# Kernel tuning notes

Hardware: AMD Instinct MI355X
Metric: run time of the kernel (lower is better)

Reference implementation:

```python
import math
import jax
import jax.numpy as jnp
from jax import lax
import numpy as np

D_MODEL = 1024
BATCH = 32
SEQ = 2048
DEPTH = 2

CTX_LEN = 256
GRID_W = 64

GLA_HEADS = 6
GLA_DK = 32
GLA_DV = 64
GLA_GATE_RANK = 16
GLA_TAU = 16.0
GLA_CHUNK = 64
NAT_HEADS = 4
NAT_DH = 64
NAT_WIN_R = 8
NAT_WIN_C = 16
RW_HEADS = 6
RW_DH = 64
RW_DECAY_RANK = 64
RW_A_RANK = 64
RW_GATE_RANK = 128
RW_GN_EPS = 64e-5
RW_DECAY_SCALE = math.exp(-0.5)

ROPE_BASE = 10000.0
LN_EPS = 1e-5

GLA_QK = GLA_HEADS * GLA_DK
GLA_V = GLA_HEADS * GLA_DV
NAT_W = NAT_HEADS * NAT_DH
RW_W = RW_HEADS * RW_DH
MIX_WIDTH = GLA_V + NAT_W + RW_W
FFN_HIDDEN = ((8 * D_MODEL + 3 * 256 - 1) // (3 * 256)) * 256

GLA_SIZES = (GLA_QK, GLA_QK, GLA_V, GLA_V, 2 * GLA_GATE_RANK)
NAT_SIZES = (NAT_W, NAT_W, NAT_W)
RW_SIZES = (RW_W, RW_W, RW_W, 2 * RW_DECAY_RANK, 2 * RW_A_RANK, RW_GATE_RANK)
GLA_COLS = 2 * GLA_QK + 2 * GLA_V + 2 * GLA_GATE_RANK
NAT_COLS = 3 * NAT_W
RW_COLS = 3 * RW_W + 2 * RW_DECAY_RANK + 2 * RW_A_RANK + RW_GATE_RANK
IN_COLS = GLA_COLS + NAT_COLS + RW_COLS


def split_cols(t, sizes):
    return jnp.split(t, [int(s) for s in np.cumsum(sizes)[:-1]], axis=-1)


def layer_norm(x, w, b):
    xf = x.astype(jnp.float32)
    mu = jnp.mean(xf, axis=-1, keepdims=True)
    var = jnp.mean(jnp.square(xf - mu), axis=-1, keepdims=True)
    return (xf - mu) * lax.rsqrt(var + LN_EPS) * w.astype(jnp.float32) + b.astype(jnp.float32)


def rms_norm(x, w):
    xf = x.astype(jnp.float32)
    return xf * lax.rsqrt(jnp.mean(jnp.square(xf), axis=-1, keepdims=True) + LN_EPS) * w.astype(jnp.float32)


def group_norm_heads(x, w, b):
    xf = x.astype(jnp.float32)
    mu = jnp.mean(xf, axis=-1, keepdims=True)
    var = jnp.mean(jnp.square(xf - mu), axis=-1, keepdims=True)
    y = (xf - mu) * lax.rsqrt(var + RW_GN_EPS)
    return y * w.reshape(RW_HEADS, RW_DH).astype(jnp.float32) + b.reshape(RW_HEADS, RW_DH).astype(jnp.float32)


def ada_modulation(cvec, w_mod, b_mod):
    m = jax.nn.silu(cvec) @ w_mod + b_mod
    return jnp.split(m, 6, axis=-1)


def axial_rope_tables(n_tok, dim):
    t = jnp.arange(n_tok, dtype=jnp.int32)
    row = (t // GRID_W).astype(jnp.float32)
    col = (t % GRID_W).astype(jnp.float32)
    n_freq = dim // 4
    inv = ROPE_BASE ** (-jnp.arange(n_freq, dtype=jnp.float32) / n_freq)
    ang = jnp.concatenate([row[:, None] * inv, col[:, None] * inv], axis=-1)
    return jnp.cos(ang), jnp.sin(ang)


def apply_rope(x, cos, sin):
    xf = x.astype(jnp.float32)
    x1, x2 = xf[..., 0::2], xf[..., 1::2]
    c, s = cos[:, None, :], sin[:, None, :]
    return jnp.stack([x1 * c - x2 * s, x1 * s + x2 * c], axis=-1).reshape(x.shape)


def gla_chunked(q, k, v, logd, s0, with_out=True):
    B, H, L, DK = q.shape
    DV = v.shape[-1]
    C = GLA_CHUNK
    N = L // C
    q, k, v = (t.astype(jnp.float32).reshape(B, H, N, C, t.shape[-1]) for t in (q, k, v))
    b = jnp.cumsum(logd.astype(jnp.float32).reshape(B, H, N, C, DK), axis=3)
    b_last = b[:, :, :, -1]
    chunk_kv = jnp.einsum('bhnck,bhncv->bhnkv', k * jnp.exp(b_last[:, :, :, None] - b), v)

    def step(S, inp):
        dec, kv = inp
        return dec[..., None] * S + kv, S

    s_final, s_start = lax.scan(step, s0, (jnp.moveaxis(jnp.exp(b_last), 2, 0), jnp.moveaxis(chunk_kv, 2, 0)))
    if not with_out:
        return None, s_final
    q_e = q * jnp.exp(b)
    k_e = k * jnp.exp(-b)
    lower = jnp.tril(jnp.ones((C, C), dtype=bool))
    att = jnp.where(lower, jnp.einsum('bhnik,bhnjk->bhnij', q_e, k_e), 0.0)
    o = (jnp.einsum('bhnij,bhnjv->bhniv', att, v)
         + jnp.einsum('bhnik,bhnkv->bhniv', q_e, jnp.moveaxis(s_start, 0, 2)))
    return o.reshape(B, H, L, DV), s_final


def gla_two_way(q, k, v, logd2, s0f, s0b, with_out=True):
    of, sf = gla_chunked(q, k, v, logd2[0], s0f, with_out)
    rev = lambda t: jnp.flip(t, axis=2)
    ob, sb = gla_chunked(rev(q), rev(k), rev(v), rev(logd2[1]), s0b, with_out)
    o = of + rev(ob) if with_out else None
    return o, sf, sb


def gla_group(parts_l, parts_c, gate_up, gate_b, norm_w, rope, ctx_out):
    def prep(parts, rope_tab):
        q, k, v, g, dn = parts
        B, L, _ = q.shape
        q = q.reshape(B, L, GLA_HEADS, GLA_DK)
        k = k.reshape(B, L, GLA_HEADS, GLA_DK)
        if rope_tab is not None:
            q = apply_rope(q, *rope_tab)
            k = apply_rope(k, *rope_tab)
        z = jnp.einsum('blgr,grk->gblk', dn.reshape(B, L, 2, GLA_GATE_RANK), gate_up) + gate_b[:, None, None, :]
        logd = jax.nn.log_sigmoid(z.astype(jnp.float32)) / GLA_TAU
        logd = logd.reshape(2, B, L, GLA_HEADS, GLA_DK).transpose(0, 1, 3, 2, 4)
        bhld = lambda t: jnp.swapaxes(t, 1, 2)
        return (bhld(q) * GLA_DK ** -0.5, bhld(k), bhld(v.reshape(B, L, GLA_HEADS, GLA_DV)), logd, g)

    def readout(o, g):
        o = jnp.swapaxes(o, 1, 2)
        B, L = o.shape[:2]
        gate = jax.nn.silu(g.reshape(B, L, GLA_HEADS, GLA_DV).astype(jnp.float32))
        return (rms_norm(o, norm_w) * gate).reshape(B, L, GLA_V)

    qc, kc, vc, dc, gc = prep(parts_c, None)
    s0 = jnp.zeros((qc.shape[0], GLA_HEADS, GLA_DK, GLA_DV), jnp.float32)
    oc, sf, sb = gla_two_way(qc, kc, vc, dc, s0, s0, ctx_out)
    ql, kl, vl, dl, gl = prep(parts_l, rope)
    ol, _, _ = gla_two_way(ql, kl, vl, dl, sf, sb)
    return readout(ol, gl), (readout(oc, gc) if ctx_out else None)


def nat_group(parts_l, parts_c, rpb, ctx_out):
    ql, kl, vl = (t.reshape(t.shape[0], t.shape[1], NAT_HEADS, NAT_DH) for t in parts_l)
    qc, kc, vc = (t.reshape(t.shape[0], t.shape[1], NAT_HEADS, NAT_DH) for t in parts_c)
    B, L = ql.shape[:2]
    R = L // GRID_W
    KR = min(NAT_WIN_R, R)
    KC = NAT_WIN_C
    scale = NAT_DH ** -0.5
    r_idx = jnp.arange(R)
    rows = jnp.clip(r_idx - KR // 2, 0, R - KR)[:, None] + jnp.arange(KR)[None, :]
    cq = jnp.arange(GRID_W)
    col0 = jnp.clip(cq - KC // 2, 0, GRID_W - KC)
    in_win = (cq[None, :] >= col0[:, None]) & (cq[None, :] < col0[:, None] + KC)
    dr = rows - r_idx[:, None] + NAT_WIN_R - 1
    dc = jnp.clip(cq[None, :] - cq[:, None], -(KC - 1), KC - 1) + KC - 1
    bias = rpb[:, dr][:, :, :, dc].transpose(0, 1, 3, 2, 4)

    qg = ql.reshape(B, R, GRID_W, NAT_HEADS, NAT_DH)
    kg = kl.reshape(B, R, GRID_W, NAT_HEADS, NAT_DH)[:, rows]
    vg = vl.reshape(B, R, GRID_W, NAT_HEADS, NAT_DH)[:, rows]
    s_loc = jnp.einsum('brqhd,brkwhd->bhrqkw', qg, kg).astype(jnp.float32) * scale + bias
    s_loc = jnp.where(in_win[:, None, :], s_loc, -jnp.inf)
    s_ctx = jnp.einsum('brqhd,bchd->bhrqc', qg, kc).astype(jnp.float32) * scale
    n_loc = KR * GRID_W
    s = jnp.concatenate([s_loc.reshape(B, NAT_HEADS, R, GRID_W, n_loc), s_ctx], axis=-1)
    p = jax.nn.softmax(s, axis=-1)
    p_loc = p[..., :n_loc].reshape(B, NAT_HEADS, R, GRID_W, KR, GRID_W)
    o = (jnp.einsum('bhrqkw,brkwhd->brqhd', p_loc, vg.astype(jnp.float32))
         + jnp.einsum('bhrqc,bchd->brqhd', p[..., n_loc:], vc.astype(jnp.float32)))
    out_l = o.reshape(B, L, NAT_W)
    if not ctx_out:
        return out_l, None
    sc = jnp.einsum('bihd,bjhd->bhij', qc, kc).astype(jnp.float32) * scale
    oc = jnp.einsum('bhij,bjhd->bihd', jax.nn.softmax(sc, axis=-1), vc.astype(jnp.float32))
    return out_l, oc.reshape(B, qc.shape[1], NAT_W)


def centred_shift(y, mu):
    pad = jnp.pad(y, ((0, 0), (1, 1), (0, 0)))
    return y + (0.5 * (pad[:, :-2] + pad[:, 2:]) - y) * mu


def rwkv7_scan(r, w, k, v, kk, a, s0):
    def step(S, inp):
        r_t, w_t, k_t, v_t, kk_t, a_t = inp
        sa = jnp.einsum('bhvk,bhk->bhv', S, -kk_t)
        S = (S * w_t[:, :, None, :] + sa[..., None] * (kk_t * a_t)[:, :, None, :]
             + v_t[..., None] * k_t[:, :, None, :])
        return S, jnp.einsum('bhvk,bhk->bhv', S, r_t)

    s_final, o = lax.scan(step, s0, tuple(jnp.moveaxis(t, 1, 0) for t in (r, w, k, v, kk, a)))
    return jnp.moveaxis(o, 0, 1), s_final


def rwkv_group(P_l, P_c, mu, w0, wd2, a0, wa2, wg2, k_k, k_a, r_k, gn_w, gn_b, ctx_out):
    def heads(t):
        return t.reshape(t.shape[:-1] + (RW_HEADS, RW_DH)).astype(jnp.float32)

    def prep(P):
        y = centred_shift(P, mu)
        r, k, v, dd, ad, gd = split_cols(y, RW_SIZES)
        B, L, _ = r.shape
        d = w0[:, None, None] + jnp.einsum('blgr,grc->gblc', jnp.tanh(dd.reshape(B, L, 2, RW_DECAY_RANK)), wd2)
        w = jnp.exp(-RW_DECAY_SCALE * jax.nn.sigmoid(d.astype(jnp.float32)))
        a = jax.nn.sigmoid((a0[:, None, None] + jnp.einsum('blgr,grc->gblc', ad.reshape(B, L, 2, RW_A_RANK), wa2)).astype(jnp.float32))
        g = jax.nn.sigmoid(gd) @ wg2
        kk = heads(k * k_k)
        kk = kk * lax.rsqrt(jnp.sum(kk * kk, axis=-1, keepdims=True) + 1e-12)
        kmod = k[None].astype(jnp.float32) * (1.0 + (a - 1.0) * k_a)
        return heads(r), heads(w), heads(kmod), heads(v), kk, heads(a), g

    def two_way(st, s0f, s0b):
        r, w, k, v, kk, a, _ = st
        of, sf = rwkv7_scan(r, w[0], k[0], v, kk, a[0], s0f)
        rev = lambda t: jnp.flip(t, axis=1)
        ob, sb = rwkv7_scan(rev(r), rev(w[1]), rev(k[1]), rev(v), rev(kk), rev(a[1]), s0b)
        return of + rev(ob), sf, sb

    def readout(o, st):
        r, _, k, v, _, _, g = st
        B, L = o.shape[:2]
# ... rest of the reference not shown
```

## Files before the change

kernel.hip:

```cpp
#include <hip/hip_runtime.h>
#include <hip/hip_cooperative_groups.h>
#include <cstdio>
#include <cstdint>
namespace cg = cooperative_groups;
namespace pg8 {
#define PG8_LAS __attribute__((address_space(3)))
typedef unsigned short bf16_t;
typedef short bf16x8 __attribute__((ext_vector_type(8)));
typedef float f32x4 __attribute__((ext_vector_type(4)));
typedef unsigned u32x4 __attribute__((ext_vector_type(4)));
constexpr int BM = 256, BK = 64, HALF = 128, HTB = HALF * BK * 2  , STAGE_BYTES = 8 * HTB, NXCD = 8, WGM = 8;

__host__ __device__ __forceinline__ int lds_byte(int r, int c) { const int st = (r >> 4) * 2 + (c >> 5), rr = r & 15, cc = c & 31, ob = rr * 64 + cc * 2; return st * 1024 + (ob ^ (((ob >> 9) & 1) << 5)); }
__host__ __device__ __forceinline__ void stage_rc(int b, int& R, int& C) { const int st = b / 1024, sb = b % 1024, swz = sb ^ (((sb >> 9) & 1) << 5); R = (st >> 1) * 16 + swz / 64; C = (st & 1) * 32 + (swz % 64) / 2; }
__host__ __device__ __forceinline__ int perm32(int rho) { const int n = rho >> 4, i = rho & 15; return 8 * (i >> 2) + 4 * n + (i & 3); }

struct Unit { int pm, pn; };
struct Gemm { const bf16_t* A; const bf16_t* Bt; int M, N, K; };

struct StaticOrder {
    int nM, nN, nwg, G, c;
    __host__ __device__ void init(int M, int N, int G_, int c_) { nM = M / BM; nN = N / BM; nwg = nM * nN; G = G_; c = c_; }
    __host__ __device__ bool next(int i, Unit& u) const {
        const long L = (long)i * G + c; if (L >= nwg) return false;
// ... 461 lines not shown
DI u32x2 vload8(const bf16_t* p) { const volatile unsigned* q = (const volatile unsigned*)p; u32x2 r; r.x = q[0]; r.y = q[1]; return r; }
struct NatPair { bf16x8 k[2][2]; u32x2 v[4][2]; u32x2 bias[2]; };
DI void nat_unit(const Params& p, int l, int id, bool isctx, int lane) {
    const bf16_t* PB = (const bf16_t*)(p.ws + WS_PB); const bf16_t* VT = (const bf16_t*)(p.ws + WS_VT); bf16_t* AY = (bf16_t*)(p.ws + WS_AY);
    const int l15 = lane & 15, g = lane >> 4;
    int b, h, r = 0, qt, qrow;
    if (!isctx) { qt = id & 3; r = (id >> 2) & 31; h = (id >> 7) & 3; b = id >> 9; qrow = b * SL + r * 64 + 16 * qt + l15; }
    else { qt = id & 15; h = (id >> 4) & 3; b = id >> 6; qrow = ML + b * CL + 16 * qt + l15; }
    const bf16_t* qp = PB + (size_t)qrow * PLD + C_NQ + h * 64 + 8 * g;
    const bf16x8 qf0 = *(const bf16x8*)qp, qf1 = *(const bf16x8*)(qp + 32);
    const int rs = min(max(r - 4, 0), 24);
    int ct_lo = 0, nct = 1;
    if (!isctx) { const int lo = min(max(16 * qt - 8, 0), 48), hi = min(max(16 * qt + 7, 0), 48) + 16; ct_lo = lo >> 4; nct = ((hi - 1) >> 4) - ct_lo + 1; }
    const int nloc = isctx ? 0 : 8 * nct, npairs = nloc / 2 + 8;
    const int qc = 16 * qt + l15, cs = min(max(qc - 8, 0), 48);
    float m = -1e30f, lsum = 0.f;
    f32x4 oacc[4];
#pragma unroll
    for (int dt = 0; dt < 4; ++dt) oacc[dt] = (f32x4){0.f, 0.f, 0.f, 0.f};
    const bf16_t* vt = VT + (size_t)(b * 4 + h) * 144 * 1024 + l15 * 16 + 4 * g;
    const bf16_t* kbase = PB + (size_t)l15 * PLD + C_NK + h * 64 + 8 * g;
    const float* rp = pin(p, I_RPB) + (size_t)((l * 4 + h) * 15) * 31;
    NatPair ring[4];
    int iti = 0, ikr = 0, icj = 0;
#define NAT_ISSUE(slot) do { __builtin_amdgcn_sched_barrier(0); _Pragma("unroll") for (int e = 0; e < 2; ++e) { int tk, keyrow; f32x4 bs = (f32x4){0.f, 0.f, 0.f, 0.f}; \
        if (iti < nloc) { const int ct = ct_lo + icj; tk = (rs + ikr) * 64 + 16 * ct; keyrow = b * SL + tk; const float* rpr = rp + (rs + ikr - r + 7) * 31; \
            _Pragma("unroll") for (int rg = 0; rg < 4; ++rg) { const int kc = 16 * ct + 4 * g + rg; const bool vis = (kc >= cs) && (kc < cs + 16); const float bv = rpr[min(max(kc - qc + 15, 0), 30)]; bs[rg] = vis ? bv : -1e30f; } \
            if (++icj == nct) { icj = 0; ++ikr; } } \
        else { const int j = (iti - nloc) * 16; tk = SL + j; keyrow = ML + b * CL + j; } \
        ++iti; ring[slot].bias[e] = (u32x2){cvtpk(bs[0], bs[1]), cvtpk(bs[2], bs[3])}; \
        const bf16_t* kp = kbase + (size_t)keyrow * PLD; ring[slot].k[e][0] = *(const bf16x8*)kp; ring[slot].k[e][1] = *(const bf16x8*)(kp + 32); \
        _Pragma("unroll") for (int dt = 0; dt < 4; ++dt) ring[slot].v[dt][e] = *(const u32x2*)(vt + (size_t)(tk >> 4) * 1024 + dt * 256); } __builtin_amdgcn_sched_barrier(0); } while (0)
#pragma unroll
    for (int j = 0; j < 4; ++j) NAT_ISSUE(j);
    for (int pi0 = 0; pi0 < npairs; pi0 += 4) {
#pragma unroll
        for (int j = 0; j < 4; ++j) {
            const int pi = pi0 + j;
            f32x4 s[2];
#pragma unroll
            for (int e = 0; e < 2; ++e) {
                f32x4 a = (f32x4){0.f, 0.f, 0.f, 0.f};
                a = MFMA16(ring[j].k[e][0], qf0, a); a = MFMA16(ring[j].k[e][1], qf1, a);
                const u32x2 bb = ring[j].bias[e];
                s[e] = a * 0.125f + (f32x4){bflo(bb.x), bfhi(bb.x), bflo(bb.y), bfhi(bb.y)};
            }
            float tmax = fmaxf(fmaxf(fmaxf(s[0][0], s[0][1]), fmaxf(s[0][2], s[0][3])), fmaxf(fmaxf(s[1][0], s[1][1]), fmaxf(s[1][2], s[1][3])));
            tmax = x32_max(x16_max(tmax));
            const float mn = fmaxf(m, tmax), corr = __expf(m - mn); m = mn;
            float pv[8]; float ps = 0.f;
#pragma unroll
            for (int i = 0; i < 8; ++i) { const float sv = s[i >> 2][i & 3]; pv[i] = sv > -1e29f ? __expf(sv - mn) : 0.f; ps += pv[i]; }
            lsum = lsum * corr + ps;
            u32x4 pk; pk.x = cvtpk(pv[0], pv[1]); pk.y = cvtpk(pv[2], pv[3]); pk.z = cvtpk(pv[4], pv[5]); pk.w = cvtpk(pv[6], pv[7]);
            const bf16x8 pf = __builtin_bit_cast(bf16x8, pk);
#pragma unroll
            for (int dt = 0; dt < 4; ++dt) {
                u32x4 vv; vv.x = ring[j].v[dt][0].x; vv.y = ring[j].v[dt][0].y; vv.z = ring[j].v[dt][1].x; vv.w = ring[j].v[dt][1].y;
                oacc[dt] = oacc[dt] * corr;
                oacc[dt] = MFMA16(__builtin_bit_cast(bf16x8, vv), pf, oacc[dt]);
            }
            if (pi + 4 < npairs) NAT_ISSUE(j);
        }
    }
#undef NAT_ISSUE
    lsum = x32_sum(x16_sum(lsum));
    const float inv = 1.0f / lsum;
    bf16_t* yp = AY + (size_t)qrow * D + 768 + h * 64 + 4 * g;
#pragma unroll
    for (int dt = 0; dt < 4; ++dt) { u32x2 o; o.x = cvtpk(oacc[dt][0] * inv, oacc[dt][1] * inv); o.y = cvtpk(oacc[dt][2] * inv, oacc[dt][3] * inv); *(u32x2*)(yp + 16 * dt) = o; }
}

constexpr int RW_STEP = 384, RW_BUF = 16 * RW_STEP, GL_STEP = 160, GL_BUF = 16 * GL_STEP, NCHUNK = (CL + SL) / 16;
DI float chunk_prefix(float x, int lane) {
#pragma unroll
    for (int d = 1; d < 16; d <<= 1) { const float t = __int_as_float(__builtin_amdgcn_ds_bpermute(((lane - 4 * d) & 63) << 2, __float_as_int(x))); x += (lane >> 2) >= d ? t : 0.f; }
    return x;
}
struct RwRaw { u32x4 d[3][3][2]; u32x4 lo[4]; };
DI void rwkv_load(const Params& p, int item, int c, RwRaw& R, int lane) {
    const int g = item & 1, h = (item >> 1) % 6, b = item / 12;
    const int ti = lane >> 2, cg = lane & 3;
    int row, ts, Ls; step_row(16 * c + ti, g, b, row, ts, Ls);
    const int rm = ts > 0 ? row - 1 : row, rp = ts < Ls - 1 ? row + 1 : row;
    const bf16_t* PB = (const bf16_t*)(p.ws + WS_PB) + C_RW + h * 64 + 16 * cg;
    const bf16_t* p0 = PB + (size_t)row * PLD; const bf16_t* pm = PB + (size_t)rm * PLD; const bf16_t* pp = PB + (size_t)rp * PLD;
#pragma unroll
    for (int a = 0; a < 3; ++a)
#pragma unroll
        for (int hf = 0; hf < 2; ++hf) { R.d[a][0][hf] = *(const u32x4*)(pm + a * 384 + 8 * hf); R.d[a][1][hf] = *(const u32x4*)(p0 + a * 384 + 8 * hf); R.d[a][2][hf] = *(const u32x4*)(pp + a * 384 + 8 * hf); }
    const bf16_t* lo = (const bf16_t*)(p.ws + WS_LO) + (size_t)row * LOLD + (g * 6 + h) * 128 + 16 * cg;
    R.lo[0] = *(const u32x4*)lo; R.lo[1] = *(const u32x4*)(lo + 8); R.lo[2] = *(const u32x4*)(lo + 64); R.lo[3] = *(const u32x4*)(lo + 72);
}
DI void rwkv_compute(const Params& p, int item, int c, const RwRaw& R, LAS float* buf, const LAS float* CST, int lane) {
    const int g = item & 1, h = (item >> 1) % 6, b = item / 12;
    const int ti = lane >> 2, cg = lane & 3;
    int row, ts, Ls; step_row(16 * c + ti, g, b, row, ts, Ls);
    const float mm = ts > 0 ? 0.5f : 0.f, mp = ts < Ls - 1 ? 0.5f : 0.f;
    float y[3][16];
#pragma unroll
    for (int a = 0; a < 3; ++a) {
        float c0[16], cm[16], cp[16];
        cvt8(R.d[a][0][0], &cm[0]); cvt8(R.d[a][0][1], &cm[8]); cvt8(R.d[a][1][0], &c0[0]); cvt8(R.d[a][1][1], &c0[8]); cvt8(R.d[a][2][0], &cp[0]); cvt8(R.d[a][2][1], &cp[8]);
#pragma unroll
        for (int j4 = 0; j4 < 4; ++j4) { const f32x4 mu = *(const LAS f32x4*)(CST + a * 64 + 16 * cg + 4 * j4);
#pragma unroll
            for (int jj = 0; jj < 4; ++jj) { const int j = 4 * j4 + jj; y[a][j] = c0[j] + ((mm * cm[j] + mp * cp[j]) - c0[j]) * mu[jj]; } }
    }
    float lw[16], a[16];
    cvt8(R.lo[0], &lw[0]); cvt8(R.lo[1], &lw[8]); cvt8(R.lo[2], &a[0]); cvt8(R.lo[3], &a[8]);
    float kkv[16]; float ss = 0.f;
#pragma unroll
    for (int j4 = 0; j4 < 4; ++j4) { const f32x4 kc = *(const LAS f32x4*)(CST + 3 * 64 + 16 * cg + 4 * j4);
#pragma unroll
        for (int jj = 0; jj < 4; ++jj) { const int j = 4 * j4 + jj; kkv[j] = y[1][j] * kc[jj]; ss += kkv[j] * kkv[j]; } }
    ss = sum4(ss);
    const float inv = rsqrtf(ss + 1e-12f);
    float bon = 0.f;
    LAS float* o = buf + ti * RW_STEP + 16 * cg;
#if SCALED_SCAN
    float P[16];
#pragma unroll
    for (int j = 0; j < 16; ++j) P[j] = chunk_prefix(lw[j], lane);
#endif
#pragma unroll
    for (int j4 = 0; j4 < 4; ++j4) {
        const f32x4 kac = *(const LAS f32x4*)(CST + 4 * 64 + 16 * cg + 4 * j4), rkc = *(const LAS f32x4*)(CST + 5 * 64 + 16 * cg + 4 * j4);
        f32x4 w4, b4, km4, r4, kk4, v4;
#pragma unroll
        for (int jj = 0; jj < 4; ++jj) { const int j = 4 * j4 + jj;
            const float kkn = kkv[j] * inv, aj = a[j];
            const float km = y[1][j] * (1.f + (aj - 1.f) * kac[jj]);
#if SCALED_SCAN
            const float eP = __expf(P[j]), eN = __expf(-P[j]), eX = __expf(lw[j] - P[j]);
            w4[jj] = eN; b4[jj] = kkn * aj * eP; km4[jj] = km * eP; r4[jj] = y[0][j] * eN; kk4[jj] = kkn * eX; v4[jj] = y[2][j];
#else
            w4[jj] = __expf(-lw[j]); b4[jj] = kkn * aj; km4[jj] = km; r4[jj] = y[0][j]; kk4[jj] = kkn; v4[jj] = y[2][j];
#endif
            bon += y[0][j] * km * rkc[jj]; }
        *(LAS f32x4*)(o + 0 * 64 + 4 * j4) = w4; *(LAS f32x4*)(o + 1 * 64 + 4 * j4) = b4; *(LAS f32x4*)(o + 2 * 64 + 4 * j4) = km4;
        *(LAS f32x4*)(o + 3 * 64 + 4 * j4) = r4; *(LAS f32x4*)(o + 4 * 64 + 4 * j4) = kk4; *(LAS f32x4*)(o + 5 * 64 + 4 * j4) = v4;
    }
    bon = sum4(bon);
    if (cg == 0) ((float*)(p.ws + WS_BON))[(size_t)row * 12 + g * 6 + h] = bon;
}
DI float xhalf_sum(float x) {
    const auto r = __builtin_amdgcn_permlane32_swap(__float_as_uint(x), __float_as_uint(x), false, false);
    return __uint_as_float(r[0]) + __uint_as_float(r[1]);
}
DI void rwkv_scan_chunk(const Params& p, int item, int c, const LAS float* buf, f32x2 (&S)[16], int lane, int hf, bool dry) {
    const int g = item & 1, h = (item >> 1) % 6, b = item / 12;
    float* LOf = (float*)(p.ws + WS_LO);
    const int kh = lane >> 5, rowi = 32 * hf + (lane & 31);
    const LAS float* bk = buf + 32 * kh;
    f32x4 KK[8];
#pragma unroll
    for (int i = 0; i < 8; ++i) KK[i] = *(const LAS f32x4*)(bk + 256 + 4 * i);
    float vv = buf[320 + rowi];
    for (int st = 0; st < 16; ++st) {
        const LAS float* W = bk + st * RW_STEP;
        const LAS float* Wn = bk + (st < 15 ? st + 1 : st) * RW_STEP;
        f32x4 U[2][8];
#pragma unroll
        for (int j = 0; j < 2; ++j) { U[0][4 * j] = *(const LAS f32x4*)(W + 4 * j); U[0][4 * j + 1] = *(const LAS f32x4*)(W + 64 + 4 * j); U[0][4 * j + 2] = *(const LAS f32x4*)(W + 128 + 4 * j); U[0][4 * j + 3] = *(const LAS f32x4*)(W + 192 + 4 * j); }
        f32x2 sacc[4];
#pragma unroll
        for (int i = 0; i < 4; ++i) sacc[i] = (f32x2){0.f, 0.f};
#pragma unroll
        for (int i = 0; i < 8; ++i) { sacc[(2 * i) & 3] += S[2 * i] * (f32x2){KK[i][0], KK[i][1]}; sacc[(2 * i + 1) & 3] += S[2 * i + 1] * (f32x2){KK[i][2], KK[i][3]}; }
        const f32x2 st2 = (sacc[0] + sacc[1]) + (sacc[2] + sacc[3]);
        const float sa = -xhalf_sum(st2[0] + st2[1]);
        const f32x2 sa2 = (f32x2){sa, sa}, vv2 = (f32x2){vv, vv};
        f32x2 oacc[4];
#pragma unroll
        for (int i = 0; i < 4; ++i) oacc[i] = (f32x2){0.f, 0.f};
        asm volatile("" : "+v"(oacc[0]), "+v"(oacc[1]) :: "memory");
#pragma unroll
        for (int gi = 0; gi < 4; ++gi) {
            const int cu = gi & 1, nx = cu ^ 1;
            if (gi < 3) {
#pragma unroll
                for (int j = 0; j < 2; ++j) { const int i = 2 * (gi + 1) + j; U[nx][4 * j] = *(const LAS f32x4*)(W + 4 * i); U[nx][4 * j + 1] = *(const LAS f32x4*)(W + 64 + 4 * i);
                    U[nx][4 * j + 2] = *(const LAS f32x4*)(W + 128 + 4 * i); U[nx][4 * j + 3] = *(const LAS f32x4*)(W + 192 + 4 * i); }
            }
            if (gi >= 2) {
#pragma unroll
                for (int j = 0; j < 4; ++j) KK[4 * (gi - 2) + j] = *(const LAS f32x4*)(Wn + 256 + 4 * (4 * (gi - 2) + j));
            }
#pragma unroll
            for (int j = 0; j < 2; ++j) { const int i = 2 * gi + j; const f32x4 w4 = U[cu][4 * j], b4 = U[cu][4 * j + 1], km4 = U[cu][4 * j + 2], r4 = U[cu][4 * j + 3];
#if SCALED_SCAN
                S[2 * i] = vv2 * (f32x2){km4[0], km4[1]} + S[2 * i]; S[2 * i] = sa2 * (f32x2){b4[0], b4[1]} + S[2 * i];
                S[2 * i + 1] = vv2 * (f32x2){km4[2], km4[3]} + S[2 * i + 1]; S[2 * i + 1] = sa2 * (f32x2){b4[2], b4[3]} + S[2 * i + 1];
                (void)w4;
#else
                f32x2 t0 = vv2 * (f32x2){km4[0], km4[1]}; t0 = sa2 * (f32x2){b4[0], b4[1]} + t0; S[2 * i] = S[2 * i] * (f32x2){w4[0], w4[1]} + t0;
                f32x2 t1 = vv2 * (f32x2){km4[2], km4[3]}; t1 = sa2 * (f32x2){b4[2], b4[3]} + t1; S[2 * i + 1] = S[2 * i + 1] * (f32x2){w4[2], w4[3]} + t1;
#endif
                oacc[(2 * i) & 3] += S[2 * i] * (f32x2){r4[0], r4[1]}; oacc[(2 * i + 1) & 3] += S[2 * i + 1] * (f32x2){r4[2], r4[3]}; }
            asm volatile("" : "+v"(oacc[0]), "+v"(oacc[1]), "+v"(oacc[2]), "+v"(oacc[3]) :: "memory");
        }
        vv = buf[(st < 15 ? st + 1 : st) * RW_STEP + 320 + rowi];
        const f32x2 o2 = (oacc[0] + oacc[1]) + (oacc[2] + oacc[3]);
        const float ov = xhalf_sum(o2[0] + o2[1]);
        int row, ts, Ls; step_row(16 * c + st, g, b, row, ts, Ls);
        if (kh == 0 && (!dry || ov == 1.2345e37f)) LOf[(size_t)row * (LOLD / 2) + (g * 6 + h) * 64 + rowi] = ov;
    }
#if SCALED_SCAN
#pragma unroll
    for (int i = 0; i < 8; ++i) { const f32x4 w4 = *(const LAS f32x4*)(bk + 15 * RW_STEP + 4 * i);
        S[2 * i] = S[2 * i] * (f32x2){w4[0], w4[1]}; S[2 * i + 1] = S[2 * i + 1] * (f32x2){w4[2], w4[3]}; }
#endif
}
struct GlRaw { u32x4 q, k, v[2], dn[2]; f32x4 rt[2]; };
DI void gla_load(const Params& p, int item, int c, GlRaw& R, int lane) {
    const int g = item & 1, h = (item >> 1) % 6, b = item / 12;
    const int ti = lane >> 2, cg = lane & 3;
    int row, ts, Ls; step_row(16 * c + ti, g, b, row, ts, Ls);
    const bf16_t* pr = (const bf16_t*)(p.ws + WS_PB) + (size_t)row * PLD;
    R.q = *(const u32x4*)(pr + C_GQ + h * 32 + 8 * cg); R.k = *(const u32x4*)(pr + C_GK + h * 32 + 8 * cg);
    R.v[0] = *(const u32x4*)(pr + C_GV + h * 64 + 16 * cg); R.v[1] = *(const u32x4*)(pr + C_GV + h * 64 + 16 * cg + 8);
    R.dn[0] = *(const u32x4*)(pr + C_GDN + 16 * g); R.dn[1] = *(const u32x4*)(pr + C_GDN + 16 * g + 8);
    const float* rt = (const float*)(p.ws + WS_ROPE) + (size_t)((Ls == SL ? ts : 0) * 16 + 4 * cg) * 2;
    R.rt[0] = *(const f32x4*)rt; R.rt[1] = *(const f32x4*)(rt + 4);
}
DI void gla_compute(const Params& p, int item, int c, const GlRaw& R, LAS float* buf, const LAS float* GU, int lane) {
    const int g = item & 1, b = item / 12;
    const int ti = lane >> 2, cg = lane & 3;
    int row, ts, Ls; step_row(16 * c + ti, g, b, row, ts, Ls);
    float q[8], k[8], v[16], dn[16];
    cvt8(R.q, q); cvt8(R.k, k); cvt8(R.v[0], &v[0]); cvt8(R.v[1], &v[8]); cvt8(R.dn[0], &dn[0]); cvt8(R.dn[1], &dn[8]);
    float al[8];
    {
        f32x4 z0 = *(const LAS f32x4*)(GU + 512 + 8 * cg), z1 = *(const LAS f32x4*)(GU + 512 + 8 * cg + 4);
#pragma unroll
        for (int rr = 0; rr < 16; ++rr) {
            if ((rr & 3) == 0) asm volatile("" : "+v"(z0), "+v"(z1) :: "memory");
            const f32x4 g0 = *(const LAS f32x4*)(GU + rr * 32 + 8 * cg), g1 = *(const LAS f32x4*)(GU + rr * 32 + 8 * cg + 4);
            z0 = z0 + g0 * dn[rr]; z1 = z1 + g1 * dn[rr]; }
#pragma unroll
        for (int j = 0; j < 8; ++j) { const float z = j < 4 ? z0[j & 3] : z1[j & 3];
            const float ls = fminf(z, 0.f) - __logf(1.f + __expf(-fabsf(z)));
#if SCALED_SCAN
            al[j] = chunk_prefix(ls * 0.0625f, lane); }
#else
            al[j] = __expf(ls * 0.0625f); }
#endif
    }
    if (Ls == SL) {
#pragma unroll
        for (int jj = 0; jj < 4; ++jj) { const float cc = R.rt[jj >> 1][2 * (jj & 1)], sn = R.rt[jj >> 1][2 * (jj & 1) + 1];
            const float q1 = q[2 * jj], q2 = q[2 * jj + 1]; q[2 * jj] = q1 * cc - q2 * sn; q[2 * jj + 1] = q1 * sn + q2 * cc;
            const float k1 = k[2 * jj], k2 = k[2 * jj + 1]; k[2 * jj] = k1 * cc - k2 * sn; k[2 * jj + 1] = k1 * sn + k2 * cc; }
    }
    LAS float* o = buf + ti * GL_STEP;
#if SCALED_SCAN
#pragma unroll
    for (int j = 0; j < 8; ++j) { const float eB = __expf(al[j]), eI = __expf(-al[j]); k[j] *= eI; q[j] *= eB; al[j] = eB; }
#endif
#pragma unroll
    for (int j4 = 0; j4 < 2; ++j4) {
        *(LAS f32x4*)(o + 8 * cg + 4 * j4) = (f32x4){al[4 * j4], al[4 * j4 + 1], al[4 * j4 + 2], al[4 * j4 + 3]};
        *(LAS f32x4*)(o + 32 + 8 * cg + 4 * j4) = (f32x4){k[4 * j4], k[4 * j4 + 1], k[4 * j4 + 2], k[4 * j4 + 3]};
        *(LAS f32x4*)(o + 64 + 8 * cg + 4 * j4) = (f32x4){q[4 * j4], q[4 * j4 + 1], q[4 * j4 + 2], q[4 * j4 + 3]} * 0.17677669529663687f; }
#pragma unroll
    for (int j4 = 0; j4 < 4; ++j4) *(LAS f32x4*)(o + 96 + 16 * cg + 4 * j4) = (f32x4){v[4 * j4], v[4 * j4 + 1], v[4 * j4 + 2], v[4 * j4 + 3]};
}
DI void gla_scan_chunk(const Params& p, int item, int c, const LAS float* buf, f32x2 (&S)[16], int lane, bool dry = false) {
    const int g = item & 1, h = (item >> 1) % 6, b = item / 12;
    bf16_t* AY = (bf16_t*)(p.ws + WS_AY);
    f32x4 U[2][12];
#pragma unroll
    for (int j = 0; j < 4; ++j) { U[0][3 * j] = ((const LAS f32x4*)buf)[j]; U[0][3 * j + 1] = ((const LAS f32x4*)buf)[8 + j]; U[0][3 * j + 2] = ((const LAS f32x4*)buf)[16 + j]; }
    float vv = buf[96 + lane];
    for (int st = 0; st < 16; ++st) {
        const LAS f32x4* W = (const LAS f32x4*)(buf + st * GL_STEP);
        const LAS float* bn = buf + (st < 15 ? st + 1 : st) * GL_STEP;
        const LAS f32x4* Wn = (const LAS f32x4*)bn;
        const f32x2 vv2 = (f32x2){vv, vv};
        f32x2 oacc[4];
#pragma unroll
        for (int i = 0; i < 4; ++i) oacc[i] = (f32x2){0.f, 0.f};
#pragma unroll
        for (int gi = 0; gi < 2; ++gi) {
            const int cu = gi, nx = gi ^ 1;
#pragma unroll
            for (int j = 0; j < 4; ++j) { const LAS f32x4* Wx = gi == 0 ? W : Wn; const int i = gi == 0 ? 4 + j : j;
                U[nx][3 * j] = Wx[i]; U[nx][3 * j + 1] = Wx[8 + i]; U[nx][3 * j + 2] = Wx[16 + i]; }
            if (gi == 1) vv = bn[96 + lane];
#pragma unroll
            for (int j = 0; j < 4; ++j) { const int i = 4 * gi + j; const f32x4 a4 = U[cu][3 * j], k4 = U[cu][3 * j + 1], q4 = U[cu][3 * j + 2];
#if SCALED_SCAN
                S[2 * i] = vv2 * (f32x2){k4[0], k4[1]} + S[2 * i]; S[2 * i + 1] = vv2 * (f32x2){k4[2], k4[3]} + S[2 * i + 1]; (void)a4;
#else
                S[2 * i] = S[2 * i] * (f32x2){a4[0], a4[1]} + vv2 * (f32x2){k4[0], k4[1]}; S[2 * i + 1] = S[2 * i + 1] * (f32x2){a4[2], a4[3]} + vv2 * (f32x2){k4[2], k4[3]};
#endif
                oacc[(2 * i) & 3] += S[2 * i] * (f32x2){q4[0], q4[1]}; oacc[(2 * i + 1) & 3] += S[2 * i + 1] * (f32x2){q4[2], q4[3]}; }
            asm volatile("" : "+v"(oacc[0]), "+v"(oacc[1]), "+v"(oacc[2]), "+v"(oacc[3]) :: "memory");
        }
        const f32x2 o2 = (oacc[0] + oacc[1]) + (oacc[2] + oacc[3]);
        int row, ts, Ls; step_row(16 * c + st, g, b, row, ts, Ls);
        { const float ov = o2[0] + o2[1]; if (!dry || ov == 1.2345e37f) AY[(size_t)row * D + g * 384 + h * 64 + lane] = f2bf(ov); }
    }
#if SCALED_SCAN
#pragma unroll
    for (int i = 0; i < 8; ++i) { const f32x4 b4 = ((const LAS f32x4*)(buf + 15 * GL_STEP))[i];
        S[2 * i] = S[2 * i] * (f32x2){b4[0], b4[1]}; S[2 * i + 1] = S[2 * i + 1] * (f32x2){b4[2], b4[3]}; }
#endif
}
DI void lds_wait_ge(volatile LAS unsigned* f, unsigned v) { while (*f < v) __builtin_amdgcn_s_sleep(1); }
DI void scan_unit_rw(const Params& p, int l, int su, LAS unsigned char* lds, int tid, int lane, int wave, bool dry, int nat_lo, int nat_hi, int nat_stride, int nnat) {
    LAS float* RWB = (LAS float*)lds; LAS float* CSB = (LAS float*)(lds + 143616);
    volatile LAS unsigned* FLG = (volatile LAS unsigned*)(lds + 146688);
    __syncthreads();
    for (int i = tid; i < 2 * 384; i += NTHR) { const int sl = i / 384, r = i % 384, a = r >> 6, ch = r & 63; const int it = 2 * su + sl, hh = (it >> 1) % 6;
        float v;
        if (a < 3) v = pin(p, I_MU)[(size_t)l * 1536 + a * 384 + hh * 64 + ch];
        else v = (a == 3 ? pin(p, I_KK) : (a == 4 ? pin(p, I_KA) : pin(p, I_RK)))[(size_t)l * 384 + hh * 64 + ch];
        CSB[i] = v; }
    if (tid < 8) FLG[tid] = 0u;
    __syncthreads();
    if (wave < 4) {
        asm volatile("" : "+v"(lane));
        const int slot = wave >> 1, hf = wave & 1, item = 2 * su + slot;
        f32x2 S[16];
#pragma unroll
        for (int i = 0; i < 16; ++i) S[i] = (f32x2){0.f, 0.f};
        for (int c = 0; c < NCHUNK; ++c) {
            lds_wait_ge(FLG + slot, (unsigned)(c + 1));
            asm volatile("" ::: "memory");
            rwkv_scan_chunk(p, item, c, RWB + (slot * 2 + (c & 1)) * RW_BUF, S, lane, hf, dry);
            asm volatile("s_waitcnt lgkmcnt(0)" ::: "memory");
            FLG[2 + slot * 2 + hf] = (unsigned)(c + 1);
        }
    } else if (wave < 6) {
        asm volatile("" : "+v"(lane));
        const int slot = wave & 1, item = 2 * su + slot;
        RwRaw R; rwkv_load(p, item, 0, R, lane);
        for (int c = 0; c < NCHUNK; ++c) {
            if (c >= 2) { lds_wait_ge(FLG + 2 + slot * 2, (unsigned)(c - 1)); lds_wait_ge(FLG + 3 + slot * 2, (unsigned)(c - 1)); }
            asm volatile("" ::: "memory");
            rwkv_compute(p, item, c, R, RWB + (slot * 2 + (c & 1)) * RW_BUF, CSB + slot * 384, lane);
            if (c + 1 < NCHUNK) rwkv_load(p, item, c + 1, R, lane);
            asm volatile("s_waitcnt lgkmcnt(0)" ::: "memory");
            FLG[slot] = (unsigned)(c + 1);
        }
    } else {
        asm volatile("" : "+v"(lane));
        for (int id = nat_lo + su * 2 + (wave - 6); id < nat_hi; id += nat_stride) { if (id < nnat) nat_unit(p, l, id, false, lane); else nat_unit(p, l, id - nnat, true, lane); }
    }
}
DI void scan_unit_gl(const Params& p, int l, int gu, LAS unsigned char* lds, int tid, int lane, int wave, bool dry) {
    LAS float* GLB = (LAS float*)lds; LAS float* GUB = (LAS float*)(lds + 122880);
    __syncthreads();
    for (int i = tid; i < 6 * 544; i += NTHR) { const int sl = i / 544, r = i % 544; const int it = 6 * gu + sl, gg = it & 1, hh = (it >> 1) % 6;
        GUB[i] = r < 512 ? pin(p, I_GUP)[((size_t)(l * 2 + gg) * 16 + (r >> 5)) * 192 + hh * 32 + (r & 31)] : pin(p, I_GB)[(size_t)(l * 2 + gg) * 192 + hh * 32 + (r - 512)]; }
    __syncthreads();
    if (wave < 6) {
        asm volatile("" : "+v"(lane));
        const int item = 6 * gu + wave;
        f32x2 Sg[16];
#pragma unroll
        for (int i = 0; i < 16; ++i) Sg[i] = (f32x2){0.f, 0.f};
        __syncthreads();
        for (int c = 0; c < NCHUNK; ++c) { gla_scan_chunk(p, item, c, GLB + (wave * 2 + (c & 1)) * GL_BUF, Sg, lane, dry); __syncthreads(); }
    } else {
        asm volatile("" : "+v"(lane));
        const int s0 = (wave - 6) * 3;
        GlRaw R0, R1, R2;
        gla_load(p, 6 * gu + s0, 0, R0, lane); gla_load(p, 6 * gu + s0 + 1, 0, R1, lane); gla_load(p, 6 * gu + s0 + 2, 0, R2, lane);
        gla_compute(p, 6 * gu + s0, 0, R0, GLB + ((s0) * 2) * GL_BUF, GUB + (s0) * 544, lane);
        gla_compute(p, 6 * gu + s0 + 1, 0, R1, GLB + ((s0 + 1) * 2) * GL_BUF, GUB + (s0 + 1) * 544, lane);
        gla_compute(p, 6 * gu + s0 + 2, 0, R2, GLB + ((s0 + 2) * 2) * GL_BUF, GUB + (s0 + 2) * 544, lane);
        gla_load(p, 6 * gu + s0, 1, R0, lane); gla_load(p, 6 * gu + s0 + 1, 1, R1, lane); gla_load(p, 6 * gu + s0 + 2, 1, R2, lane);
        __syncthreads();
        for (int c = 0; c < NCHUNK; ++c) {
            if (c + 1 < NCHUNK) { const int nb = (c + 1) & 1;
                gla_compute(p, 6 * gu + s0, c + 1, R0, GLB + ((s0) * 2 + nb) * GL_BUF, GUB + (s0) * 544, lane);
                gla_compute(p, 6 * gu + s0 + 1, c + 1, R1, GLB + ((s0 + 1) * 2 + nb) * GL_BUF, GUB + (s0 + 1) * 544, lane);
                gla_compute(p, 6 * gu + s0 + 2, c + 1, R2, GLB + ((s0 + 2) * 2 + nb) * GL_BUF, GUB + (s0 + 2) * 544, lane);
                if (c + 2 < NCHUNK) { gla_load(p, 6 * gu + s0, c + 2, R0, lane); gla_load(p, 6 * gu + s0 + 1, c + 2, R1, lane); gla_load(p, 6 * gu + s0 + 2, c + 2, R2, lane); } }
            __syncthreads(); }
    }
}
DI void phase_mixers(const Params& p, int l, LAS unsigned char* lds, int tid, int lane, int wave, bool dry = false, int which = 3) {
    const int G = gridDim.x, bx = blockIdx.x;
    const int nnat = NB * 4 * 32 * 4, nnatc = l == 0 ? NB * 4 * 16 : 0, ntot = nnat + nnatc;
    const int n_in = (G == 256 && (which & 2)) ? min(ntot, 384 * NAT_IN) : 0;
    if (which & 1) for (int u = bx; u < 256; u += G) { if (u < 192) scan_unit_rw(p, l, u, lds, tid, lane, wave, dry, 0, n_in, 384, nnat); else scan_unit_gl(p, l, u - 192, lds, tid, lane, wave, dry); }
    if (which & 2) for (int id = n_in + bx * NWAVE + wave; id < ntot; id += G * NWAVE) { if (id < nnat) nat_unit(p, l, id, false, lane); else nat_unit(p, l, id - nnat, true, lane); }
}

DI void phase_readout(const Params& p, int l, int nrows, int lane, int wave, bool dry = false) {
    const int gw = blockIdx.x * NWAVE + wave, NGW = gridDim.x * NWAVE;
    const bf16_t* PB = (const bf16_t*)(p.ws + WS_PB); bf16_t* AY = (bf16_t*)(p.ws + WS_AY);
    const float* LOf = (const float*)(p.ws + WS_LO); const bf16_t* LOb = (const bf16_t*)(p.ws + WS_LO); const float* BON = (const float*)(p.ws + WS_BON);
    const bool act = lane < 48; const int c8 = act ? 8 * lane : 0, h = c8 >> 6;
    float nw[8], gnw[8], gnb[8], mu[8];
    { const float* a = pin(p, I_GNW) + l * 64 + (c8 & 63); const float* b = pin(p, I_GNWT) + l * 384 + c8; const float* c = pin(p, I_GNB) + l * 384 + c8; const float* d = pin(p, I_MU) + (size_t)l * 1536 + 768 + c8;
#pragma unroll
      for (int j = 0; j < 8; ++j) { nw[j] = a[j]; gnw[j] = b[j]; gnb[j] = c[j]; mu[j] = d[j]; } }
    for (int row = gw; row < nrows; row += NGW) {
        const bool lat = row < ML; const int t = lat ? (row & (SL - 1)) : ((row - ML) & (CL - 1)); const int Ls = lat ? SL : CL;
        const bf16_t* pr = PB + (size_t)row * PLD; bf16_t* yr = AY + (size_t)row * D;
        const u32x4 r_of = *(const u32x4*)(yr + c8), r_ob = *(const u32x4*)(yr + 384 + c8), r_gg = *(const u32x4*)(pr + C_GG + c8);
        const u32x4 r_nat = *(const u32x4*)(yr + 768 + 8 * (lane & 31));
        const float* lf = LOf + (size_t)row * (LOLD / 2) + c8;
        const f32x4 f0 = *(const f32x4*)lf, f1 = *(const f32x4*)(lf + 4), b0 = *(const f32x4*)(lf + 384), b1 = *(const f32x4*)(lf + 388);
        const bf16_t* pv = pr + C_RW + 768 + c8;
        const u32x4 r_v0 = *(const u32x4*)pv, r_vm = *(const u32x4*)(t > 0 ? pv - PLD : pv), r_vp = *(const u32x4*)(t < Ls - 1 ? pv + PLD : pv);
        const u32x4 r_gt = *(const u32x4*)(LOb + (size_t)row * LOLD + 1536 + c8);
        const float bon = BON[(size_t)row * 12 + h] + BON[(size_t)row * 12 + 6 + h];
        const float mm = t > 0 ? 0.5f : 0.f, mp = t < Ls - 1 ? 0.5f : 0.f;
        float of[8], ob[8], gg[8], v0[8], vm[8], vp[8], gt[8];
        cvt8(r_of, of); cvt8(r_ob, ob); cvt8(r_gg, gg); cvt8(r_v0, v0); cvt8(r_vm, vm); cvt8(r_vp, vp); cvt8(r_gt, gt);
        float og[8], orw[8]; float ss = 0.f, sm = 0.f;
#pragma unroll
        for (int j = 0; j < 8; ++j) { og[j] = of[j] + ob[j]; ss += og[j] * og[j]; orw[j] = (j < 4 ? f0[j & 3] : f1[j & 3]) + (j < 4 ? b0[j & 3] : b1[j & 3]); sm += orw[j]; }
        ss = sum8(ss); sm = sum8(sm);
        const float mean = sm * (1.f / 64.f); float sq = 0.f;
#pragma unroll
        for (int j = 0; j < 8; ++j) { orw[j] -= mean; sq += orw[j] * orw[j]; }
        sq = sum8(sq);
        float e1 = 1e-5f, e2 = 64e-5f; asm volatile("" : "+v"(e1), "+v"(e2));
        const float rg = rsqrtf(ss * (1.f / 64.f) + e1), rn = rsqrtf(sq * (1.f / 64.f) + e2);
        float yg[8], yw[8];
#pragma unroll
        for (int j = 0; j < 8; ++j) { yg[j] = og[j] * rg * nw[j] * (gg[j] * sigm(gg[j]));
            const float vs = v0[j] + ((mm * vm[j] + mp * vp[j]) - v0[j]) * mu[j];
            yw[j] = (orw[j] * rn * gnw[j] + gnb[j] + bon * vs) * gt[j]; }
        asm volatile("s_waitcnt vmcnt(0)" ::: "memory");
        const bool okst = !dry || yg[0] == 1.2345e37f;
        if (act && okst) { u32x4 o; o.x = cvtpk(yg[0], yg[1]); o.y = cvtpk(yg[2], yg[3]); o.z = cvtpk(yg[4], yg[5]); o.w = cvtpk(yg[6], yg[7]); *(u32x4*)(yr + c8) = o;
            u32x4 w; w.x = cvtpk(yw[0], yw[1]); w.y = cvtpk(yw[2], yw[3]); w.z = cvtpk(yw[4], yw[5]); w.w = cvtpk(yw[6], yw[7]); *(u32x4*)(yr + 640 + c8) = w; }
        if (lane < 32 && okst) *(u32x4*)(yr + 384 + 8 * lane) = r_nat;
    }
}

#define XB_TMO      128
#define XB_XCNT(j)  (256  + 64 * (j))
#define XB_XSUB(j)  (1280 + 64 * (j))
#define XB_XGEN(j)  (2304 + 64 * (j))
#define XB_TOP      3328
#define XB_TOPGEN   3392
#define XCD_BAR_WORDS 3456
#define XB_SPIN_CAP (1u << 18)

__device__ __forceinline__ unsigned xb_ld(unsigned* p)              { return __hip_atomic_load(p, __ATOMIC_RELAXED, __HIP_MEMORY_SCOPE_AGENT); }
__device__ __forceinline__ unsigned xb_add(unsigned* p, unsigned v) { return __hip_atomic_fetch_add(p, v, __ATOMIC_RELAXED, __HIP_MEMORY_SCOPE_AGENT); }
__device__ __forceinline__ unsigned xb_xcc_id() { return (unsigned)__builtin_amdgcn_s_getreg((3 << 11) | 20) & 0xFu; }
#define XB_SPIN(cond, bar) do { unsigned _sp = 0; while (cond) { __builtin_amdgcn_s_sleep(1); \
    if ((++_sp & 255u) == 0u) { if (xb_ld(&(bar)[XB_TMO])) break; if (_sp > XB_SPIN_CAP) { atomicAdd(&(bar)[XB_TMO], 1u); break; } } } } while (0)

struct XcdBarrier {
    unsigned* bar; unsigned x;
    volatile LAS unsigned* st;
};

__device__ __forceinline__ XcdBarrier xcd_barrier_post(unsigned* bar, volatile LAS unsigned* st, int tid) {
    XcdBarrier b; b.bar = bar; b.x = xb_xcc_id(); b.st = st;
    if (tid == 0) (void)xb_add(&bar[XB_XCNT(b.x)], 1u);
    return b;
}
__device__ __forceinline__ void xcd_barrier_complete(unsigned* bar, unsigned x, unsigned& nloc, unsigned& nx) {
    const unsigned G = gridDim.x * gridDim.y * gridDim.z;
    unsigned sum, cnt, mine, sp = 0u;
    for (;;) {
        sum = 0u; cnt = 0u; mine = 0u;
#pragma unroll
        for (unsigned j = 0; j < 16; ++j) { const unsigned c = xb_ld(&bar[XB_XCNT(j)]); sum += c; cnt += (c > 0u) ? 1u : 0u; mine = (j == x) ? c : mine; }
        if (sum == G) break;
        __builtin_amdgcn_s_sleep(1);
        if ((++sp & 255u) == 0u) { if (xb_ld(&bar[XB_TMO])) break; if (sp > XB_SPIN_CAP) { atomicAdd(&bar[XB_TMO], 1u); break; } }
    }
    nloc = mine > 0u ? mine : 1u; nx = cnt > 0u ? cnt : 1u;
}

__device__ __forceinline__ void xcd_barrier(const XcdBarrier& b, int tid) {
    asm volatile("s_waitcnt vmcnt(0)" ::: "memory");
    __syncthreads();
    if (tid == 0) {
        unsigned* bar = b.bar;
        __builtin_amdgcn_s_waitcnt(0);
        unsigned nloc = b.st[0], nx = b.st[1];
        if (nloc == 0u) { xcd_barrier_complete(bar, b.x, nloc, nx); b.st[0] = nloc; b.st[1] = nx; }
        const unsigned old = xb_add(&bar[XB_XSUB(b.x)], 1u);
        const unsigned gen = old / nloc;
        if (old + 1u == (gen + 1u) * nloc) {
            __builtin_amdgcn_fence(__ATOMIC_RELEASE, "agent");
            asm volatile("s_waitcnt vmcnt(0)" ::: "memory");
            const unsigned og = xb_add(&bar[XB_TOP], 1u);
            const unsigned tg = og / nx;
            if (og + 1u == (tg + 1u) * nx) xb_add(&bar[XB_TOPGEN], 1u);
            else XB_SPIN(xb_ld(&bar[XB_TOPGEN]) == tg, bar);
            __builtin_amdgcn_fence(__ATOMIC_ACQUIRE, "agent");
            xb_add(&bar[XB_XGEN(b.x)], 1u);
            asm volatile("s_waitcnt vmcnt(0)" ::: "memory");
        } else {
            XB_SPIN(xb_ld(&bar[XB_XGEN(b.x)]) == gen, bar);
            __builtin_amdgcn_fence(__ATOMIC_ACQUIRE, "agent");
            asm volatile("s_waitcnt vmcnt(0)" ::: "memory");
        }
    }
    __syncthreads();
}


DI void grid_sync_probe() { cg::this_grid().sync(); }
DI void run_step(const Params& p, const int step, LAS unsigned char* lds, int tid, int lane, int wave, bool dry = false) {
    const int G = gridDim.x, bx = blockIdx.x;
    unsigned char* ws = p.ws;
    const float* MOD = (const float*)(ws + WS_MOD);
    float* TC = (float*)(ws + WS_VT);
    {
        const int l = step < 2 ? 0 : (step - 2) / 10, st = step < 2 ? -1 : (step - 2) % 10;
        unsigned char* wl = ws + (size_t)l * WLB;
        const float* modl = MOD + (size_t)l * 33 * 6144;
        const int Mff = l == 0 ? MT : ML;
        if (st == 0 || st == 2 || st == 5 || st == 7 || st == 8) {
            const bf16_t* gA = (const bf16_t*)(ws + WS_AY); const bf16_t* gB; int gM = Mff, gN = 1024, gK = 1024, mode = 2;
            bf16_t* eO = (bf16_t*)(ws + WS_PB); const float* ex = (const float*)p.out; const float* exc = (const float*)TC; int gofs = 2 * 1024;
            if (st == 0) { gB = (const bf16_t*)(wl + OFF_WIN); gM = MT; gN = PLD; mode = 0; }
            else if (st == 2) { gB = (const bf16_t*)(wl + OFF_BT2); gM = MT; gN = 2048; gK = 384; mode = 1; eO = (bf16_t*)(ws + WS_LO); }
            else if (st == 5) { gB = (const bf16_t*)(wl + OFF_WOUT); if (l == 0) { ex = pin(p, I_X); exc = pin(p, I_CTX); } }
            else if (st == 7) { gB = (const bf16_t*)(wl + OFF_W13); gN = 2 * FH; mode = 3; }
            else { gA = (const bf16_t*)(ws + WS_PB); gB = (const bf16_t*)(wl + OFF_W2); gK = FH; gofs = 5 * 1024; }
            asm volatile("" : "+s"(gK), "+s"(gM), "+s"(gN), "+s"(mode), "+s"(gofs));
            asm volatile("" : "+s"(gA), "+s"(gB), "+s"(eO), "+s"(ex), "+s"(exc));
            const pg8::Gemm g{gA, gB, gM, gN, gK};
            const pg8::EpiAny E{mode, pg8::EpiStoreBf16{eO, PLD}, pg8::EpiLora{eO, pin(p, I_W0) + (size_t)l * 768, pin(p, I_A0) + (size_t)l * 768},
                                pg8::EpiRes{ex, exc, p.out, TC, modl, gofs}, pg8::EpiSwiglu{eO}};
            pg8::StaticOrder S; S.init(g.M, g.N, G, bx);
#if defined(PROBE_GEMM)
            int nrep = (st == 0 || st == 2 || st == 7) ? 2 : 1; asm volatile("" : "+s"(nrep));
#pragma unroll 1
// ... 106 lines not shown
```

Measured before the change: 8.663 ms.

## Replace block barriers in GLA scan with per-wave LDS flag handshakes

The GLA scan unit now pairs each producer wave with its consumer scan wave through LDS flag counters instead of a block-wide __syncthreads after every chunk, so each scan wave proceeds as soon as its own double-buffered chunk is ready. Separately, the per-step output address computation via step_row in both the RWKV and GLA scan loops is replaced by a pointer computed once and advanced by a signed stride. Together these aim to cut barrier stalls and address arithmetic from the serial scan critical path. The cost is spin-waiting on volatile LDS flags. Correctness also depends on the flag protocol, the explicit lgkmcnt waits, and the assumption that rows are contiguous with a fixed step within a chunk.

```diff
diff --git a/kernel.hip b/kernel.hip
--- a/kernel.hip
+++ b/kernel.hip
@@ -637,6 +637,8 @@
     const int g = item & 1, h = (item >> 1) % 6, b = item / 12;
     float* LOf = (float*)(p.ws + WS_LO);
     const int kh = lane >> 5, rowi = 32 * hf + (lane & 31);
+    int row0, ts0, Ls0; step_row(16 * c, g, b, row0, ts0, Ls0);
+    float* op = LOf + (size_t)row0 * (LOLD / 2) + (g * 6 + h) * 64 + rowi; const long ostep = g ? -(long)(LOLD / 2) : (long)(LOLD / 2);
     const LAS float* bk = buf + 32 * kh;
     f32x4 KK[8];
 #pragma unroll
@@ -688,8 +690,8 @@
         vv = buf[(st < 15 ? st + 1 : st) * RW_STEP + 320 + rowi];
         const f32x2 o2 = (oacc[0] + oacc[1]) + (oacc[2] + oacc[3]);
         const float ov = xhalf_sum(o2[0] + o2[1]);
-        int row, ts, Ls; step_row(16 * c + st, g, b, row, ts, Ls);
-        if (kh == 0 && (!dry || ov == 1.2345e37f)) LOf[(size_t)row * (LOLD / 2) + (g * 6 + h) * 64 + rowi] = ov;
+        if (kh == 0 && (!dry || ov == 1.2345e37f)) *op = ov;
+        op += ostep;
     }
 #if SCALED_SCAN
 #pragma unroll
@@ -754,6 +756,8 @@
 DI void gla_scan_chunk(const Params& p, int item, int c, const LAS float* buf, f32x2 (&S)[16], int lane, bool dry = false) {
     const int g = item & 1, h = (item >> 1) % 6, b = item / 12;
     bf16_t* AY = (bf16_t*)(p.ws + WS_AY);
+    int row0, ts0, Ls0; step_row(16 * c, g, b, row0, ts0, Ls0);
+    bf16_t* op = AY + (size_t)row0 * D + g * 384 + h * 64 + lane; const long ostep = g ? -(long)D : (long)D;
     f32x4 U[2][12];
 #pragma unroll
     for (int j = 0; j < 4; ++j) { U[0][3 * j] = ((const LAS f32x4*)buf)[j]; U[0][3 * j + 1] = ((const LAS f32x4*)buf)[8 + j]; U[0][3 * j + 2] = ((const LAS f32x4*)buf)[16 + j]; }
@@ -784,8 +788,8 @@
             asm volatile("" : "+v"(oacc[0]), "+v"(oacc[1]), "+v"(oacc[2]), "+v"(oacc[3]) :: "memory");
         }
         const f32x2 o2 = (oacc[0] + oacc[1]) + (oacc[2] + oacc[3]);
-        int row, ts, Ls; step_row(16 * c + st, g, b, row, ts, Ls);
-        { const float ov = o2[0] + o2[1]; if (!dry || ov == 1.2345e37f) AY[(size_t)row * D + g * 384 + h * 64 + lane] = f2bf(ov); }
+        { const float ov = o2[0] + o2[1]; if (!dry || ov == 1.2345e37f) *op = f2bf(ov); }
+        op += ostep;
     }
 #if SCALED_SCAN
 #pragma unroll
@@ -837,9 +841,11 @@
 }
 DI void scan_unit_gl(const Params& p, int l, int gu, LAS unsigned char* lds, int tid, int lane, int wave, bool dry) {
     LAS float* GLB = (LAS float*)lds; LAS float* GUB = (LAS float*)(lds + 122880);
+    volatile LAS unsigned* FLG = (volatile LAS unsigned*)(lds + 135936);
     __syncthreads();
     for (int i = tid; i < 6 * 544; i += NTHR) { const int sl = i / 544, r = i % 544; const int it = 6 * gu + sl, gg = it & 1, hh = (it >> 1) % 6;
         GUB[i] = r < 512 ? pin(p, I_GUP)[((size_t)(l * 2 + gg) * 16 + (r >> 5)) * 192 + hh * 32 + (r & 31)] : pin(p, I_GB)[(size_t)(l * 2 + gg) * 192 + hh * 32 + (r - 512)]; }
+    if (tid < 12) FLG[tid] = 0u;
     __syncthreads();
     if (wave < 6) {
         asm volatile("" : "+v"(lane));
@@ -847,25 +853,37 @@
         f32x2 Sg[16];
 #pragma unroll
         for (int i = 0; i < 16; ++i) Sg[i] = (f32x2){0.f, 0.f};
-        __syncthreads();
-        for (int c = 0; c < NCHUNK; ++c) { gla_scan_chunk(p, item, c, GLB + (wave * 2 + (c & 1)) * GL_BUF, Sg, lane, dry); __syncthreads(); }
+        for (int c = 0; c < NCHUNK; ++c) {
+            lds_wait_ge(FLG + wave, (unsigned)(c + 1));
+            asm volatile("" ::: "memory");
+            gla_scan_chunk(p, item, c, GLB + (wave * 2 + (c & 1)) * GL_BUF, Sg, lane, dry);
+            asm volatile("s_waitcnt lgkmcnt(0)" ::: "memory");
+            FLG[6 + wave] = (unsigned)(c + 1);
+        }
     } else {
         asm volatile("" : "+v"(lane));
         const int s0 = (wave - 6) * 3;
         GlRaw R0, R1, R2;
         gla_load(p, 6 * gu + s0, 0, R0, lane); gla_load(p, 6 * gu + s0 + 1, 0, R1, lane); gla_load(p, 6 * gu + s0 + 2, 0, R2, lane);
-        gla_compute(p, 6 * gu + s0, 0, R0, GLB + ((s0) * 2) * GL_BUF, GUB + (s0) * 544, lane);
-        gla_compute(p, 6 * gu + s0 + 1, 0, R1, GLB + ((s0 + 1) * 2) * GL_BUF, GUB + (s0 + 1) * 544, lane);
-        gla_compute(p, 6 * gu + s0 + 2, 0, R2, GLB + ((s0 + 2) * 2) * GL_BUF, GUB + (s0 + 2) * 544, lane);
-        gla_load(p, 6 * gu + s0, 1, R0, lane); gla_load(p, 6 * gu + s0 + 1, 1, R1, lane); gla_load(p, 6 * gu + s0 + 2, 1, R2, lane);
-        __syncthreads();
         for (int c = 0; c < NCHUNK; ++c) {
-            if (c + 1 < NCHUNK) { const int nb = (c + 1) & 1;
-                gla_compute(p, 6 * gu + s0, c + 1, R0, GLB + ((s0) * 2 + nb) * GL_BUF, GUB + (s0) * 544, lane);
-                gla_compute(p, 6 * gu + s0 + 1, c + 1, R1, GLB + ((s0 + 1) * 2 + nb) * GL_BUF, GUB + (s0 + 1) * 544, lane);
-                gla_compute(p, 6 * gu + s0 + 2, c + 1, R2, GLB + ((s0 + 2) * 2 + nb) * GL_BUF, GUB + (s0 + 2) * 544, lane);
-                if (c + 2 < NCHUNK) { gla_load(p, 6 * gu + s0, c + 2, R0, lane); gla_load(p, 6 * gu + s0 + 1, c + 2, R1, lane); gla_load(p, 6 * gu + s0 + 2, c + 2, R2, lane); } }
-            __syncthreads(); }
+            const int nb = c & 1;
+            if (c >= 2) lds_wait_ge(FLG + 6 + s0, (unsigned)(c - 1));
+            asm volatile("" ::: "memory");
+            gla_compute(p, 6 * gu + s0, c, R0, GLB + ((s0) * 2 + nb) * GL_BUF, GUB + (s0) * 544, lane);
+            asm volatile("s_waitcnt lgkmcnt(0)" ::: "memory");
+            FLG[s0] = (unsigned)(c + 1);
+            if (c >= 2) lds_wait_ge(FLG + 6 + s0 + 1, (unsigned)(c - 1));
+            asm volatile("" ::: "memory");
+            gla_compute(p, 6 * gu + s0 + 1, c, R1, GLB + ((s0 + 1) * 2 + nb) * GL_BUF, GUB + (s0 + 1) * 544, lane);
+            asm volatile("s_waitcnt lgkmcnt(0)" ::: "memory");
+            FLG[s0 + 1] = (unsigned)(c + 1);
+            if (c >= 2) lds_wait_ge(FLG + 6 + s0 + 2, (unsigned)(c - 1));
+            asm volatile("" ::: "memory");
+            gla_compute(p, 6 * gu + s0 + 2, c, R2, GLB + ((s0 + 2) * 2 + nb) * GL_BUF, GUB + (s0 + 2) * 544, lane);
+            asm volatile("s_waitcnt lgkmcnt(0)" ::: "memory");
+            FLG[s0 + 2] = (unsigned)(c + 1);
+            if (c + 1 < NCHUNK) { gla_load(p, 6 * gu + s0, c + 1, R0, lane); gla_load(p, 6 * gu + s0 + 1, c + 1, R1, lane); gla_load(p, 6 * gu + s0 + 2, c + 1, R2, lane); }
+        }
     }
 }
 DI void phase_mixers(const Params& p, int l, LAS unsigned char* lds, int tid, int lane, int wave, bool dry = false, int which = 3) {
```

New measurement: 8.639 ms. No clear change (-0.3%).
